# Performance work log

Hardware: AMD Instinct MI355X
Metric: run time of the kernel (lower is better)

The kernel has to match this reference:

```python
"""Hybrid bidirectional encoder block: parallel S5 state-space branch and short gated-convolution branch.

One trunk layer (DEPTH layers in general):
  xn = RMSNorm(h)
  [u, z_a, v, b, c, z_b, g_a, g_b] = xn @ W_in          (single combined input projection)
  branch A (S5, bidirectional): y = Re(C_fwd s_fwd) + Re(C_bwd s_bwd) + D*u ; y = GLU(gelu(y)) ; y_a = y * silu(z_a)
  branch B (short gated conv):  y_b = b * conv3_centred(c * v) * silu(z_b)
  merged = sigmoid(g_a) * (y_a @ W_branch_a) + sigmoid(g_b) * (y_b @ W_branch_b)
  h = h + merged @ W_out
final: RMSNorm(h)

Input x: (BATCH, SEQ, D_MODEL) float32.  Output: (BATCH, SEQ, D_MODEL).
"""
import math
import jax, jax.numpy as jnp
from jax import lax
import numpy as np

D_MODEL = 1024
BATCH = 8
SEQ = 4096
DEPTH = 1

D_SSM = D_MODEL
SSM_GROUP = 16
N_GROUPS = D_SSM // SSM_GROUP
STATE = 64
N_DIR = 2
DT_MIN = 1e-3
DT_MAX = 1e-1
D_CONV = D_MODEL
CONV_W = 3
EPS = 1e-6
SPLIT_SIZES = (D_SSM, D_SSM, D_CONV, D_CONV, D_CONV, D_CONV, D_MODEL, D_MODEL)
D_IN_PROJ = sum(SPLIT_SIZES)


def rmsnorm(x, g):
    xf = x.astype(jnp.float32)
    xf = xf * lax.rsqrt(jnp.mean(xf * xf, axis=-1, keepdims=True) + EPS)
    return (xf * g.astype(jnp.float32)).astype(x.dtype)


def cmul(ar, ai, br, bi):
    """Complex multiply with separate real / imaginary parts."""
    return ar * br - ai * bi, ar * bi + ai * br


def s5_scan(u, lam_re, lam_im, log_dt, b_re, b_im, c_re, c_im, reverse):
    """One direction of an S5 layer over groups.
    u: (B, L, G, H) float32; lam_*: (G, P); log_dt: (G,); b_*: (G, P, H); c_*: (G, H, P).
    Returns Re(C s_t): (B, L, G, H)."""
    lam_re = lam_re.astype(jnp.float32)
    lam_im = lam_im.astype(jnp.float32)
    dt = jnp.exp(log_dt.astype(jnp.float32))[:, None]
    mag = jnp.exp(lam_re * dt)
    ab_re, ab_im = mag * jnp.cos(lam_im * dt), mag * jnp.sin(lam_im * dt)
    den = lam_re * lam_re + lam_im * lam_im
    nr, ni = ab_re - 1.0, ab_im
    coef_re = (nr * lam_re + ni * lam_im) / den
    coef_im = (ni * lam_re - nr * lam_im) / den
    bb_re, bb_im = cmul(coef_re[..., None], coef_im[..., None],
                        b_re.astype(jnp.float32), b_im.astype(jnp.float32))
    bu_re = jnp.einsum('blgh,gph->blgp', u, bb_re)
    bu_im = jnp.einsum('blgh,gph->blgp', u, bb_im)
    a_re = jnp.broadcast_to(ab_re, bu_re.shape)
    a_im = jnp.broadcast_to(ab_im, bu_re.shape)

    def combine(e1, e2):
        a1r, a1i, b1r, b1i = e1
        a2r, a2i, b2r, b2i = e2
        ar, ai = cmul(a2r, a2i, a1r, a1i)
        tr, ti = cmul(a2r, a2i, b1r, b1i)
        return ar, ai, tr + b2r, ti + b2i

    _, _, s_re, s_im = lax.associative_scan(combine, (a_re, a_im, bu_re, bu_im),
                                            axis=1, reverse=reverse)
    return (jnp.einsum('blgp,ghp->blgh', s_re, c_re.astype(jnp.float32))
            - jnp.einsum('blgp,ghp->blgh', s_im, c_im.astype(jnp.float32)))


def setup_inputs(seed: int = 0) -> dict:
    key = jax.random.key(seed)
    ks = jax.random.split(key, 20)
    f32 = jnp.float32
    x = jax.random.normal(ks[0], (BATCH, SEQ, D_MODEL), f32)
    norm_g = 1.0 + 0.02 * jax.random.normal(ks[1], (DEPTH, D_MODEL), f32)
    w_in = jax.random.normal(ks[2], (DEPTH, D_MODEL, D_IN_PROJ), f32) * D_MODEL ** -0.5
    n = jnp.arange(STATE, dtype=f32)
    lam_re = -0.5 + 0.01 * jax.random.normal(ks[3], (DEPTH, N_DIR, N_GROUPS, STATE), f32)
    lam_im = math.pi * n + 0.01 * jax.random.normal(ks[4], (DEPTH, N_DIR, N_GROUPS, STATE), f32)
    log_dt = jax.random.uniform(ks[5], (DEPTH, N_DIR, N_GROUPS), f32,
                                minval=math.log(DT_MIN), maxval=math.log(DT_MAX))
    b_scale = (2.0 * SSM_GROUP) ** -0.5
    c_scale = (2.0 * STATE) ** -0.5
    ssm_b_re = jax.random.normal(ks[6], (DEPTH, N_DIR, N_GROUPS, STATE, SSM_GROUP), f32) * b_scale
    ssm_b_im = jax.random.normal(ks[7], (DEPTH, N_DIR, N_GROUPS, STATE, SSM_GROUP), f32) * b_scale
    ssm_c_re = jax.random.normal(ks[8], (DEPTH, N_DIR, N_GROUPS, SSM_GROUP, STATE), f32) * c_scale
    ssm_c_im = jax.random.normal(ks[9], (DEPTH, N_DIR, N_GROUPS, SSM_GROUP, STATE), f32) * c_scale
    ssm_d = jax.random.normal(ks[10], (DEPTH, D_SSM), f32)
    w_glu = jax.random.normal(ks[11], (DEPTH, D_SSM, D_SSM), f32) * D_SSM ** -0.5
    conv_w = jax.random.normal(ks[12], (DEPTH, CONV_W, D_CONV), f32) * CONV_W ** -0.5
    conv_b = 0.01 * jax.random.normal(ks[13], (DEPTH, D_CONV), f32)
    w_branch_a = jax.random.normal(ks[14], (DEPTH, D_SSM, D_MODEL), f32) * D_SSM ** -0.5
    w_branch_b = jax.random.normal(ks[15], (DEPTH, D_CONV, D_MODEL), f32) * D_CONV ** -0.5
    w_out = jax.random.normal(ks[16], (DEPTH, D_MODEL, D_MODEL), f32) * D_MODEL ** -0.5
    final_g = 1.0 + 0.02 * jax.random.normal(ks[17], (D_MODEL,), f32)
    return {"x": x, "norm_g": norm_g, "w_in": w_in, "lam_re": lam_re, "lam_im": lam_im,
            "log_dt": log_dt, "ssm_b_re": ssm_b_re, "ssm_b_im": ssm_b_im,
            "ssm_c_re": ssm_c_re, "ssm_c_im": ssm_c_im, "ssm_d": ssm_d, "w_glu": w_glu,
            "conv_w": conv_w, "conv_b": conv_b, "w_branch_a": w_branch_a,
            "w_branch_b": w_branch_b, "w_out": w_out, "final_g": final_g}


def reference(x, norm_g, w_in, lam_re, lam_im, log_dt, ssm_b_re, ssm_b_im, ssm_c_re,
              ssm_c_im, ssm_d, w_glu, conv_w, conv_b, w_branch_a, w_branch_b, w_out,
              final_g):
    B, L, _ = x.shape
    split_idx = [int(i) for i in np.cumsum(np.array(SPLIT_SIZES))[:-1]]
    h = x
    for layer in range(DEPTH):
        xn = rmsnorm(h, norm_g[layer])
        proj = jnp.einsum('bld,de->ble', xn, w_in[layer])
        u, z_a, v, b_g, c_g, z_b, g_a, g_b = jnp.split(proj, split_idx, axis=-1)

        uf = u.astype(jnp.float32).reshape(B, L, N_GROUPS, SSM_GROUP)
        y = ssm_d[layer].astype(jnp.float32).reshape(N_GROUPS, SSM_GROUP) * uf
        for d in range(N_DIR):
            y = y + s5_scan(uf, lam_re[layer, d], lam_im[layer, d], log_dt[layer, d],
                            ssm_b_re[layer, d], ssm_b_im[layer, d],
                            ssm_c_re[layer, d], ssm_c_im[layer, d], reverse=(d == 1))
        y = jax.nn.gelu(y.reshape(B, L, D_SSM).astype(x.dtype))
        y = y * jax.nn.sigmoid(jnp.einsum('ble,ef->blf', y, w_glu[layer]))
        y_a = y * jax.nn.silu(z_a)

        cv = c_g * v
        pad = (CONV_W - 1) // 2
        cvp = jnp.pad(cv, ((0, 0), (pad, CONV_W - 1 - pad), (0, 0)))
        conv = conv_b[layer]
        for k in range(CONV_W):
            conv = conv + cvp[:, k:k + L] * conv_w[layer, k]
        y_b = b_g * conv * jax.nn.silu(z_b)

        o_a = jnp.einsum('ble,ed->bld', y_a, w_branch_a[layer])
        o_b = jnp.einsum('ble,ed->bld', y_b, w_branch_b[layer])
        merged = jax.nn.sigmoid(g_a) * o_a + jax.nn.sigmoid(g_b) * o_b
        h = h + jnp.einsum('bld,de->ble', merged, w_out[layer])
    return rmsnorm(h, final_g)
```

## Files before the change

### kernel.hip

```cpp
#include <hip/hip_runtime.h>
#include <hip/hip_cooperative_groups.h>
#include <cstdio>
#include <cstdint>
namespace cg = cooperative_groups;
namespace pg8 {
#define PG8_LAS __attribute__((address_space(3)))
typedef unsigned short bf16_t;
typedef short bf16x8 __attribute__((ext_vector_type(8)));
typedef float f32x4 __attribute__((ext_vector_type(4)));
typedef unsigned u32x4 __attribute__((ext_vector_type(4)));
constexpr int BM = 256, BK = 64, HALF = 128, HTB = HALF * BK * 2  , STAGE_BYTES = 8 * HTB, NXCD = 8, WGM = 8;

__host__ __device__ __forceinline__ int lds_byte(int r, int c) { const int st = (r >> 4) * 2 + (c >> 5), rr = r & 15, cc = c & 31, ob = rr * 64 + cc * 2; return st * 1024 + (ob ^ (((ob >> 9) & 1) << 5)); }
__host__ __device__ __forceinline__ void stage_rc(int b, int& R, int& C) { const int st = b / 1024, sb = b % 1024, swz = sb ^ (((sb >> 9) & 1) << 5); R = (st >> 1) * 16 + swz / 64; C = (st & 1) * 32 + (swz % 64) / 2; }
__host__ __device__ __forceinline__ int perm32(int rho) { const int n = rho >> 4, i = rho & 15; return 8 * (i >> 2) + 4 * n + (i & 3); }

struct Unit { int pm, pn; };
struct Gemm { const bf16_t* A; const bf16_t* Bt; int lda, ldb, K; };

struct StaticOrder {
    int nM, nN, nwg, G, c;
    __host__ __device__ void init(int M, int N, int G_, int c_) { nM = M / BM; nN = N / BM; nwg = nM * nN; G = G_; c = c_; }
    __host__ __device__ bool next(int i, Unit& u) const {
        const long L = (long)i * G + c; if (L >= nwg) return false;
        int wgid = (int)L; { const int q = nwg / NXCD, r = nwg % NXCD, xcd = wgid % NXCD, off = wgid / NXCD; wgid = (xcd < r ? xcd * (q + 1) : r * (q + 1) + (xcd - r) * q) + off; }
        const int nig = WGM * nN, gid = wgid / nig, fm = gid * WGM, gsz = (nM - fm) < WGM ? (nM - fm) : WGM;
        u.pm = fm + ((wgid % nig) % gsz); u.pn = (wgid % nig) / gsz; return true;
    }
    __device__ __forceinline__ void a_ready(const Unit&) const {}
    __device__ __forceinline__ void done(const Unit&) const {}
};

template <class Epi, class Sched, bool ALIGN_EPI = false, bool SP2 = false>
__device__ __forceinline__ void gemm_phase(PG8_LAS unsigned char* lds, const Gemm g, const Sched& S, const Epi& E) {
    const int tid = threadIdx.x, wid = __builtin_amdgcn_readfirstlane(tid >> 6), lane = tid & 63, wr = wid >> 2, wc = wid & 3, fr = lane & 15, fq = lane >> 4;
    const int K = g.K, nt = K / BK;
    unsigned voffA[2], voffB[2];
#pragma unroll
    for (int i = 0; i < 2; ++i) { int R, C; stage_rc(tid * 16 + i * 8192, R, C); const int Rb = Epi::PERM ? ((R & ~31) + perm32(R & 31)) : R;
        voffA[i] = (unsigned)(R * g.lda + C) * 2u; voffB[i] = (unsigned)(Rb * g.ldb + C) * 2u; }
    const size_t kstep = (size_t)(BK * 2);
    const size_t hstepA = (size_t)HALF * g.lda * 2, hstepB = (size_t)HALF * g.ldb * 2;
    const size_t tstepA = 2 * hstepA, tstepB = 2 * hstepB;
    const unsigned ldsw = (unsigned)wid * 1024u;
    const int aoff = lds_byte(wr * 64 + fr, fq * 8), boff = lds_byte(wc * 32 + fr, fq * 8);
#define PG8_SA(b, h) (((b) * 2 + (h)) * HTB)
#define PG8_SB(b, h) ((4 + (b) * 2 + (h)) * HTB)
#define PG8_STAGE(bufoff, gbase, voff) do { _Pragma("unroll") for (int _i = 0; _i < 2; ++_i) \
        __builtin_amdgcn_global_load_lds((const unsigned*)((const char*)(gbase) + (voff)[_i]), (PG8_LAS unsigned*)(lds + (bufoff) + ldsw + _i * 8192), 16, 0, 0); } while (0)
#define PG8_LDA(dst, b, h) do { _Pragma("unroll") for (int m = 0; m < 4; ++m) _Pragma("unroll") for (int k = 0; k < 2; ++k) dst[m][k] = *(const PG8_LAS bf16x8*)(lds + PG8_SA(b, h) + aoff + m * 2048 + k * 1024); } while (0)
#define PG8_LDB(dst, b, h) do { _Pragma("unroll") for (int n = 0; n < 2; ++n) _Pragma("unroll") for (int k = 0; k < 2; ++k) dst[n][k] = *(const PG8_LAS bf16x8*)(lds + PG8_SB(b, h) + boff + n * 2048 + k * 1024); } while (0)
#define PG8_MMA(ai, bj, At, Bt) do { __builtin_amdgcn_s_setprio(1); _Pragma("unroll") for (int m = 0; m < 4; ++m) _Pragma("unroll") for (int n = 0; n < 2; ++n) _Pragma("unroll") for (int k = 0; k < 2; ++k) \
        acc[ai][bj][m][n] = __builtin_amdgcn_mfma_f32_16x16x32_bf16(Bt[n][k], At[m][k], acc[ai][bj][m][n], 0, 0, 0); __builtin_amdgcn_s_setprio(0); } while (0)
#define PG8_WAIT_V(n) asm volatile("s_waitcnt vmcnt(" #n ")" ::: "memory")
#define PG8_WAIT_L(n) asm volatile("s_waitcnt lgkmcnt(" #n ")" ::: "memory")
#define PG8_BAR __builtin_amdgcn_s_barrier()
#define PG8_SCHED __builtin_amdgcn_sched_barrier(0)
    Unit cur, nxt; int ui = 0;
    if (!S.next(0, cur)) return;
    f32x4 acc[2][2][4][2];
#pragma unroll
    for (int a = 0; a < 2; ++a)
#pragma unroll
        for (int b = 0; b < 2; ++b)
#pragma unroll
            for (int m = 0; m < 4; ++m)
#pragma unroll
                for (int n = 0; n < 2; ++n) acc[a][b][m][n] = (f32x4){0.f, 0.f, 0.f, 0.f};
    bf16x8 At[4][2], B0[2][2], B1[2][2];
    const char* cA = (const char*)g.A + (size_t)cur.pm * tstepA; const char* cB = (const char*)g.Bt + (size_t)cur.pn * tstepB;
    S.a_ready(cur);
    if constexpr (SP2) {
        PG8_STAGE(PG8_SB(0, 0), cB, voffB); PG8_STAGE(PG8_SB(0, 1), cB + hstepB, voffB); PG8_STAGE(PG8_SA(0, 0), cA, voffA); PG8_STAGE(PG8_SA(0, 1), cA + hstepA, voffA);
        if (wr == 1) PG8_BAR;
        PG8_WAIT_V(2); PG8_BAR;
        PG8_STAGE(PG8_SB(1, 0), cB + kstep, voffB); PG8_STAGE(PG8_SA(1, 0), cA + kstep, voffA); PG8_STAGE(PG8_SB(1, 1), cB + hstepB + kstep, voffB);
        PG8_WAIT_V(6); PG8_BAR;
    } else {
        PG8_STAGE(PG8_SB(0, 0), cB, voffB); PG8_STAGE(PG8_SA(0, 0), cA, voffA); PG8_STAGE(PG8_SB(0, 1), cB + hstepB, voffB); PG8_STAGE(PG8_SA(0, 1), cA + hstepA, voffA);
        if (wr == 1) PG8_BAR;
        PG8_WAIT_V(4); PG8_BAR;
        PG8_STAGE(PG8_SB(1, 0), cB + kstep, voffB); PG8_STAGE(PG8_SA(1, 0), cA + kstep, voffA); PG8_STAGE(PG8_SB(1, 1), cB + hstepB + kstep, voffB);
        PG8_WAIT_V(6); PG8_BAR;
    }
    for (;;) {
        const bool has_next = S.next(ui + 1, nxt);
        const char* nA = has_next ? (const char*)g.A + (size_t)nxt.pm * tstepA : cA; const char* nB = has_next ? (const char*)g.Bt + (size_t)nxt.pn * tstepB : cB;
        for (int t = 0; t < nt; t += 2) {
            const bool last = (t == nt - 2);
            const char* a1 = cA + (size_t)(t + 1) * kstep;
            const char* a2 = last ? nA : cA + (size_t)(t + 2) * kstep; const char* b2 = last ? nB : cB + (size_t)(t + 2) * kstep;
            const char* a3 = a2 + kstep; const char* b3 = b2 + kstep;
            if (last && has_next) S.a_ready(nxt);
            if constexpr (SP2) {
            PG8_LDB(B0, 0, 0); PG8_LDB(B1, 0, 1); PG8_SCHED; PG8_LDA(At, 0, 0); PG8_STAGE(PG8_SA(1, 1), a1 + hstepA, voffA);
            PG8_WAIT_V(8); PG8_WAIT_L(0); PG8_BAR; PG8_MMA(0, 0, At, B0); PG8_MMA(0, 1, At, B1); PG8_BAR; PG8_SCHED;
            PG8_LDA(At, 0, 1); PG8_STAGE(PG8_SB(0, 0), b2, voffB); PG8_STAGE(PG8_SB(0, 1), b2 + hstepB, voffB); PG8_STAGE(PG8_SA(0, 0), a2, voffA);
            PG8_WAIT_V(8); PG8_WAIT_L(0); PG8_BAR; PG8_MMA(1, 0, At, B0); PG8_MMA(1, 1, At, B1); PG8_BAR; PG8_SCHED;
            PG8_LDB(B0, 1, 0); PG8_LDB(B1, 1, 1); PG8_SCHED; PG8_LDA(At, 1, 0); PG8_STAGE(PG8_SA(0, 1), a2 + hstepA, voffA);
            PG8_WAIT_V(8); PG8_WAIT_L(0); PG8_BAR; PG8_MMA(0, 0, At, B0); PG8_MMA(0, 1, At, B1); PG8_BAR; PG8_SCHED;
            PG8_LDA(At, 1, 1); PG8_STAGE(PG8_SB(1, 0), b3, voffB); PG8_STAGE(PG8_SB(1, 1), b3 + hstepB, voffB); PG8_STAGE(PG8_SA(1, 0), a3, voffA);
            PG8_WAIT_V(8); PG8_WAIT_L(0); PG8_BAR; PG8_MMA(1, 0, At, B0); PG8_MMA(1, 1, At, B1); PG8_BAR; PG8_SCHED;
            } else {
            PG8_LDB(B0, 0, 0); PG8_SCHED; PG8_LDA(At, 0, 0); PG8_STAGE(PG8_SA(1, 1), a1 + hstepA, voffA);
            PG8_WAIT_L(8); PG8_BAR; PG8_WAIT_L(0); PG8_MMA(0, 0, At, B0); PG8_BAR; PG8_SCHED;
            PG8_LDB(B1, 0, 1); PG8_STAGE(PG8_SB(0, 0), b2, voffB);
            PG8_BAR; PG8_WAIT_L(0); PG8_MMA(0, 1, At, B1); PG8_BAR;
            PG8_LDA(At, 0, 1); PG8_STAGE(PG8_SA(0, 0), a2, voffA);
            PG8_BAR; PG8_WAIT_L(0); PG8_MMA(1, 0, At, B0); PG8_BAR; PG8_SCHED;
            PG8_STAGE(PG8_SB(0, 1), b2 + hstepB, voffB);
            PG8_WAIT_V(6); PG8_BAR; PG8_MMA(1, 1, At, B1); PG8_BAR;
            PG8_LDB(B0, 1, 0); PG8_SCHED; PG8_LDA(At, 1, 0); PG8_STAGE(PG8_SA(0, 1), a2 + hstepA, voffA);
            PG8_WAIT_L(8); PG8_BAR; PG8_WAIT_L(0); PG8_MMA(0, 0, At, B0); PG8_BAR; PG8_SCHED;
            PG8_LDB(B1, 1, 1); PG8_STAGE(PG8_SB(1, 0), b3, voffB);
            PG8_BAR; PG8_WAIT_L(0); PG8_MMA(0, 1, At, B1); PG8_BAR;
            PG8_LDA(At, 1, 1); PG8_STAGE(PG8_SA(1, 0), a3, voffA);
            PG8_BAR; PG8_WAIT_L(0); PG8_MMA(1, 0, At, B0); PG8_BAR; PG8_SCHED;
            PG8_STAGE(PG8_SB(1, 1), b3 + hstepB, voffB);
            PG8_WAIT_V(6); PG8_BAR; PG8_MMA(1, 1, At, B1); PG8_BAR;
            }
        }
        if constexpr (ALIGN_EPI) { if (wr == 0) PG8_BAR; }
        if constexpr (!Epi::AFTER_DRAIN) { E(acc, cur, wr, wc, fr, fq); S.done(cur); }
        if (!has_next) break;
#pragma unroll
        for (int a = 0; a < 2; ++a)
#pragma unroll
            for (int b = 0; b < 2; ++b)
#pragma unroll
                for (int m = 0; m < 4; ++m)
#pragma unroll
                    for (int n = 0; n < 2; ++n) acc[a][b][m][n] = (f32x4){0.f, 0.f, 0.f, 0.f};
        cur = nxt; cA = nA; cB = nB; ++ui;
        if constexpr (ALIGN_EPI) { if (wr == 1) PG8_BAR; }
    }
    PG8_WAIT_V(0);
    if constexpr (!ALIGN_EPI) { if (wr == 0) PG8_BAR; }
    PG8_BAR;
    if constexpr (Epi::AFTER_DRAIN) { E.fused(acc, cur, wr, wc, fr, fq, lds, wid, lane); S.done(cur); }
#undef PG8_SA
#undef PG8_SB
#undef PG8_STAGE
#undef PG8_LDA
#undef PG8_LDB
#undef PG8_MMA
#undef PG8_WAIT_V
#undef PG8_WAIT_L
#undef PG8_BAR
#undef PG8_SCHED
}
}
namespace pg8 {
typedef __bf16 bf16x2n __attribute__((ext_vector_type(2)));
typedef float f32x2n __attribute__((ext_vector_type(2)));
__device__ __forceinline__ unsigned cvt_pk_bf16(float lo, float hi) { const f32x2n v = {lo, hi}; const bf16x2n b = __builtin_convertvector(v, bf16x2n); return __builtin_bit_cast(unsigned, b); }
__device__ __forceinline__ float fsig(float x) { return __builtin_amdgcn_rcpf(1.0f + __builtin_amdgcn_exp2f(-1.44269504089f * x)); }
__device__ __forceinline__ float fsilu(float x) { return x * fsig(x); }
__device__ __forceinline__ float fgelu(float y) { return y * fsig(1.59576912161f * (y + 0.044715f * y * y * y)); }
__device__ __forceinline__ f32x4 vsig(f32x4 v) { return (f32x4){fsig(v[0]), fsig(v[1]), fsig(v[2]), fsig(v[3])}; }
__device__ __forceinline__ f32x4 vsilu(f32x4 v) { return (f32x4){fsilu(v[0]), fsilu(v[1]), fsilu(v[2]), fsilu(v[3])}; }
__device__ __forceinline__ f32x4 vgelu(f32x4 v) { return (f32x4){fgelu(v[0]), fgelu(v[1]), fgelu(v[2]), fgelu(v[3])}; }
__device__ __forceinline__ u32x4 pack8(f32x4 a, f32x4 b) { u32x4 w; w.x = cvt_pk_bf16(a[0], a[1]); w.y = cvt_pk_bf16(a[2], a[3]); w.z = cvt_pk_bf16(b[0], b[1]); w.w = cvt_pk_bf16(b[2], b[3]); return w; }
__device__ __forceinline__ void unpack8(u32x4 w, f32x4& a, f32x4& b) {
    a[0] = __uint_as_float(w.x << 16); a[1] = __uint_as_float(w.x & 0xffff0000u); a[2] = __uint_as_float(w.y << 16); a[3] = __uint_as_float(w.y & 0xffff0000u);
    b[0] = __uint_as_float(w.z << 16); b[1] = __uint_as_float(w.z & 0xffff0000u); b[2] = __uint_as_float(w.w << 16); b[3] = __uint_as_float(w.w & 0xffff0000u); }

struct EpiP1 {
    static constexpr bool PERM = true, AFTER_DRAIN = false;
    bf16_t *ACAT, *SZA, *CV, *BZ, *SGA, *SGB; int pn_off;
    __device__ __forceinline__ void operator()(const f32x4 (&acc)[2][2][4][2], const Unit& u, int wr, int wc, int fr, int fq) const {
        const int pn = u.pn + pn_off, row0 = u.pm * BM + wr * 64 + fr, cl = wc * 32 + 8 * fq;
        if (pn < 4) {
#pragma unroll
            for (int ai = 0; ai < 2; ++ai)
#pragma unroll
                for (int m = 0; m < 4; ++m) { const int r = row0 + ai * HALF + m * 16;
#pragma unroll
                    for (int bj = 0; bj < 2; ++bj) { const int col = pn * 256 + bj * HALF + cl, g = col >> 4, h0 = col & 15;
                        *(u32x4*)(ACAT + ((size_t)(g * 1024 + (r >> 5)) * 768 + (r & 31) * 16 + h0)) = pack8(acc[ai][bj][m][0], acc[ai][bj][m][1]); } }
        } else if (pn < 12) {
#pragma unroll
            for (int ai = 0; ai < 2; ++ai)
#pragma unroll
                for (int m = 0; m < 4; ++m) { bf16_t* rowp = CV + (size_t)(row0 + ai * HALF + m * 16) * 1024 + (pn - 4) * 128 + cl;
                    *(u32x4*)rowp = pack8(acc[ai][0][m][0] * acc[ai][1][m][0], acc[ai][0][m][1] * acc[ai][1][m][1]); }
        } else if (pn < 20) {
#pragma unroll
            for (int ai = 0; ai < 2; ++ai)
#pragma unroll
                for (int m = 0; m < 4; ++m) { bf16_t* rowp = BZ + (size_t)(row0 + ai * HALF + m * 16) * 1024 + (pn - 12) * 128 + cl;
                    *(u32x4*)rowp = pack8(acc[ai][0][m][0] * vsilu(acc[ai][1][m][0]), acc[ai][0][m][1] * vsilu(acc[ai][1][m][1])); }
        } else if (pn < 24) {
#pragma unroll
            for (int ai = 0; ai < 2; ++ai)
#pragma unroll
                for (int m = 0; m < 4; ++m) { bf16_t* rowp = SZA + (size_t)(row0 + ai * HALF + m * 16) * 1024 + (pn - 20) * 256 + cl;
#pragma unroll
                    for (int bj = 0; bj < 2; ++bj) *(u32x4*)(rowp + bj * HALF) = pack8(vsilu(acc[ai][bj][m][0]), vsilu(acc[ai][bj][m][1])); }
        } else {
            bf16_t* base = pn < 28 ? SGA + (pn - 24) * 256 : SGB + (pn - 28) * 256;
#pragma unroll
            for (int ai = 0; ai < 2; ++ai)
#pragma unroll
                for (int m = 0; m < 4; ++m) { bf16_t* rowp = base + (size_t)(row0 + ai * HALF + m * 16) * 1024 + cl;
#pragma unroll
                    for (int bj = 0; bj < 2; ++bj) *(u32x4*)(rowp + bj * HALF) = pack8(vsig(acc[ai][bj][m][0]), vsig(acc[ai][bj][m][1])); }
        }
    }
};
struct EpiE {
    static constexpr bool PERM = true, AFTER_DRAIN = false;
    bf16_t* E;
    __device__ __forceinline__ void operator()(const f32x4 (&acc)[2][2][4][2], const Unit& u, int wr, int wc, int fr, int fq) const {
        const int row0 = u.pm * BM + wr * 64 + fr, cl = wc * 32 + 8 * fq;
#pragma unroll
        for (int ai = 0; ai < 2; ++ai)
#pragma unroll
            for (int m = 0; m < 4; ++m) { bf16_t* rowp = E + (size_t)(row0 + ai * HALF + m * 16) * 256 + cl;
#pragma unroll
                for (int bj = 0; bj < 2; ++bj) *(u32x4*)(rowp + bj * HALF) = pack8(acc[ai][bj][m][0], acc[ai][bj][m][1]); }
    }
};
struct EpiY {
    static constexpr bool PERM = true, AFTER_DRAIN = false;
    bf16_t* GY;
    __device__ __forceinline__ void operator()(const f32x4 (&acc)[2][2][4][2], const Unit& u, int wr, int wc, int fr, int fq) const {
        const int g = u.pm >> 2, n0 = (u.pm & 3) * 256 + wr * 64 + fr, oc0 = (u.pn & 1) * 256 + wc * 32 + 8 * fq;
#pragma unroll
        for (int ai = 0; ai < 2; ++ai)
#pragma unroll
            for (int m = 0; m < 4; ++m) { const int n = n0 + ai * HALF + m * 16, b = n >> 7, c = n & 127;
#pragma unroll
                for (int bj = 0; bj < 2; ++bj) { const int oc = oc0 + bj * HALF, i = oc >> 4, h0 = oc & 15; const size_t tok = (size_t)b * 4096 + c * 32 + i;
                    *(u32x4*)(GY + tok * 1024 + g * 16 + h0) = pack8(vgelu(acc[ai][bj][m][0]), vgelu(acc[ai][bj][m][1])); } }
    }
};
struct EpiGLU {
    static constexpr bool PERM = true, AFTER_DRAIN = false;
    const bf16_t *GY, *SZA; bf16_t* YA;
    __device__ __forceinline__ void operator()(const f32x4 (&acc)[2][2][4][2], const Unit& u, int wr, int wc, int fr, int fq) const {
        const int row0 = u.pm * BM + wr * 64 + fr, col0 = u.pn * BM + wc * 32 + 8 * fq;
#pragma unroll
        for (int ai = 0; ai < 2; ++ai)
#pragma unroll
            for (int m = 0; m < 4; ++m) { const size_t off = (size_t)(row0 + ai * HALF + m * 16) * 1024 + col0;
#pragma unroll
                for (int bj = 0; bj < 2; ++bj) { f32x4 g0, g1, z0, z1; unpack8(*(const u32x4*)(GY + off + bj * HALF), g0, g1); unpack8(*(const u32x4*)(SZA + off + bj * HALF), z0, z1);
                    *(u32x4*)(YA + off + bj * HALF) = pack8(g0 * vsig(acc[ai][bj][m][0]) * z0, g1 * vsig(acc[ai][bj][m][1]) * z1); } }
    }
};
template <bool ADD> struct EpiGate {
    static constexpr bool PERM = true, AFTER_DRAIN = false;
    const bf16_t *SG, *PREV; bf16_t* O;
    __device__ __forceinline__ void operator()(const f32x4 (&acc)[2][2][4][2], const Unit& u, int wr, int wc, int fr, int fq) const {
        const int row0 = u.pm * BM + wr * 64 + fr, col0 = u.pn * BM + wc * 32 + 8 * fq;
#pragma unroll
        for (int ai = 0; ai < 2; ++ai)
#pragma unroll
            for (int m = 0; m < 4; ++m) { const size_t off = (size_t)(row0 + ai * HALF + m * 16) * 1024 + col0;
#pragma unroll
                for (int bj = 0; bj < 2; ++bj) { f32x4 s0, s1; unpack8(*(const u32x4*)(SG + off + bj * HALF), s0, s1);
                    f32x4 v0 = s0 * acc[ai][bj][m][0], v1 = s1 * acc[ai][bj][m][1];
                    if (ADD) { f32x4 p0, p1; unpack8(*(const u32x4*)(PREV + off + bj * HALF), p0, p1); v0 += p0; v1 += p1; }
                    *(u32x4*)(O + off + bj * HALF) = pack8(v0, v1); } }
    }
};
struct EpiOut {
    static constexpr bool PERM = false, AFTER_DRAIN = false;
    const float* X; float* O; float* SSQ;
    __device__ __forceinline__ void operator()(const f32x4 (&acc)[2][2][4][2], const Unit& u, int wr, int wc, int fr, int fq) const {
        const int row0 = u.pm * BM + wr * 64 + fr, col0 = u.pn * BM + wc * 32 + 4 * fq;
#pragma unroll
        for (int ai = 0; ai < 2; ++ai)
#pragma unroll
            for (int m = 0; m < 4; ++m) { const int r = row0 + ai * HALF + m * 16; const size_t off = (size_t)r * 1024 + col0; float s = 0.f;
#pragma unroll
                for (int bj = 0; bj < 2; ++bj)
#pragma unroll
                    for (int n = 0; n < 2; ++n) { const f32x4 h = *(const f32x4*)(X + off + bj * HALF + n * 16) + acc[ai][bj][m][n];
                        *(f32x4*)(O + off + bj * HALF + n * 16) = h; s += (h[0] * h[0] + h[1] * h[1]) + (h[2] * h[2] + h[3] * h[3]); }
                s += __shfl_xor(s, 16); s += __shfl_xor(s, 32);
                if (fq == 0) SSQ[(size_t)r * 16 + u.pn * 4 + wc] = s; }
    }
};
struct GroupOrder {
    int per_g, nj, total, G, c;
    __device__ __forceinline__ bool next(int i, Unit& u) const { const int L = i * G + c; if (L >= total) return false; const int g = L / per_g, rem = L - g * per_g, r = rem / nj, j = rem - r * nj; u.pm = g * 4 + r; u.pn = g * nj + j; return true; }
    __device__ __forceinline__ void a_ready(const Unit&) const {}
    __device__ __forceinline__ void done(const Unit&) const {}
};
}

namespace pg8 {
template <class Epi, class Sched>
__device__ __forceinline__ void gemm_phase_ref(const Gemm g, const Sched& S, const Epi& E) {
    const int tid = threadIdx.x, wid = __builtin_amdgcn_readfirstlane(tid >> 6), lane = tid & 63, wr = wid >> 2, wc = wid & 3, fr = lane & 15, fq = lane >> 4;
    Unit u;
    for (int ui = 0; S.next(ui, u); ++ui) {
        f32x4 acc[2][2][4][2];
#pragma unroll
        for (int a = 0; a < 2; ++a)
#pragma unroll
            for (int b = 0; b < 2; ++b)
#pragma unroll
                for (int m = 0; m < 4; ++m)
#pragma unroll
                    for (int n = 0; n < 2; ++n) acc[a][b][m][n] = (f32x4){0.f, 0.f, 0.f, 0.f};
        const bf16_t* Ab = g.A + (size_t)u.pm * 256 * g.lda + (size_t)(wr * 64 + fr) * g.lda;
        const bf16_t* Bb = g.Bt + (size_t)u.pn * 256 * g.ldb + (size_t)(wc * 32) * g.ldb;
        for (int k = 0; k < g.K; k += 8) {
#pragma unroll
            for (int ai = 0; ai < 2; ++ai) {
                f32x4 a0[4], a1[4];
#pragma unroll
                for (int m = 0; m < 4; ++m) unpack8(*(const u32x4*)(Ab + (size_t)(ai * 128 + m * 16) * g.lda + k), a0[m], a1[m]);
#pragma unroll
                for (int bj = 0; bj < 2; ++bj)
#pragma unroll
                    for (int n = 0; n < 2; ++n)
#pragma unroll
                        for (int e = 0; e < 4; ++e) {
                            const int col = bj * 128 + (Epi::PERM ? 8 * fq + 4 * n + e : 16 * n + 4 * fq + e);
                            f32x4 b0, b1; unpack8(*(const u32x4*)(Bb + (size_t)col * g.ldb + k), b0, b1);
#pragma unroll
                            for (int m = 0; m < 4; ++m) { const f32x4 p = a0[m] * b0 + a1[m] * b1; acc[ai][bj][m][n][e] += (p[0] + p[1]) + (p[2] + p[3]); }
                        }
                asm volatile("" ::: "memory");
            }
        }
        E(acc, u, wr, wc, fr, fq);
    }
}
}
#ifndef REFMASK
#define REFMASK 0x0
#endif
#define RUN_GEMM(PH, EPI, SCHED, g, S, Ep) do { if constexpr ((REFMASK >> (PH)) & 1) pg8::gemm_phase_ref<EPI, SCHED>(g, S, Ep); else pg8::gemm_phase<EPI, SCHED, true, true>(lds, g, S, Ep); } while (0)
constexpr int NWAVES = 8, NTHR = 512;
constexpr int M = 32768, D = 1024, SEQ = 4096, NIN = 8192, NG = 64, KA = 768;
constexpr float EPS = 1e-6f;
constexpr size_t MiB = 1u << 20;
constexpr size_t WS_BAR = 512 * 1024  , WS_AT = 0, WS_SSQ = 1 * MiB, WS_WIN = 4 * MiB, WS_WGLU = 20 * MiB, WS_WA = 22 * MiB, WS_WB = 24 * MiB, WS_WOUT = 26 * MiB, WS_PT = 28 * MiB, WS_MQT = 44 * MiB;
constexpr size_t WS_XN = 96 * MiB  , WS_ACAT = 160 * MiB  , WS_E = 256 * MiB  ;
constexpr size_t WS_CV = 288 * MiB  , WS_BZ = 352 * MiB  , WS_YB = 416 * MiB  , WS_END = 480 * MiB;
constexpr int LDS_BYTES = 147456;
#define LAS __attribute__((address_space(3)))
typedef unsigned short bf16;
typedef unsigned v4u __attribute__((ext_vector_type(4)));
typedef float f32x4 __attribute__((ext_vector_type(4)));
#define LDS_WAIT() asm volatile("s_waitcnt lgkmcnt(0)" ::: "memory")
__device__ __forceinline__ unsigned pk2(float lo, float hi) { return pg8::cvt_pk_bf16(lo, hi); }
__device__ __forceinline__ float wave_sum(float v) {
#pragma unroll
    for (int o = 1; o < 64; o <<= 1) v += __shfl_xor(v, o);
    return v;
}
__device__ __forceinline__ int win_src(int j) {
    const int pn = j >> 8, jj = j & 255;
    if (pn < 4) return pn * 256 + jj;
    if (pn < 12) { const int q = pn - 4; return jj < 128 ? 2048 + q * 128 + jj : 4096 + q * 128 + (jj - 128); }
    if (pn < 20) { const int q = pn - 12; return jj < 128 ? 3072 + q * 128 + jj : 5120 + q * 128 + (jj - 128); }
    if (pn < 24) return 1024 + (pn - 20) * 256 + jj;
    if (pn < 28) return 6144 + (pn - 24) * 256 + jj;
    return 7168 + (pn - 28) * 256 + jj;
}
__device__ __forceinline__ void p0_transpose_item(const float* W, int ldw, int src_col0, bf16* WT, int K, int dst_row0, int k0, LAS float* scr, int lane) {
#pragma unroll 8
    for (int i = 0; i < 32; ++i) { const int kk = 2 * i + (lane >> 5); scr[kk * 33 + (lane & 31)] = W[(size_t)(k0 + kk) * ldw + src_col0 + (lane & 31)]; }
    LDS_WAIT(); asm volatile("" ::: "memory");
    const int c = lane & 7;
#pragma unroll
    for (int j = 0; j < 4; ++j) { const int n = (lane >> 3) + 8 * j; const LAS float* s = scr + (8 * c) * 33 + n;
        v4u o; o.x = pk2(s[0 * 33], s[1 * 33]); o.y = pk2(s[2 * 33], s[3 * 33]); o.z = pk2(s[4 * 33], s[5 * 33]); o.w = pk2(s[6 * 33], s[7 * 33]);
        *(v4u*)(WT + (size_t)(dst_row0 + n) * K + k0 + 8 * c) = o; }
    LDS_WAIT(); asm volatile("" ::: "memory");
}
typedef __attribute__((address_space(1))) unsigned gu32;
#define XB_TMO      128
#define XB_XCNT(j)  (256  + 64 * (j))
#define XB_XSUB(j)  (1280 + 64 * (j))
#define XB_XGEN(j)  (2304 + 64 * (j))
#define XB_TOP      3328
#define XB_TOPGEN   3392
#define XCD_BAR_WORDS 3456
#define XB_SPIN_CAP (1u << 18)

__device__ __forceinline__ unsigned xb_ld(unsigned* p)              { return __hip_atomic_load(p, __ATOMIC_RELAXED, __HIP_MEMORY_SCOPE_AGENT); }
__device__ __forceinline__ unsigned xb_add(unsigned* p, unsigned v) { return __hip_atomic_fetch_add(p, v, __ATOMIC_RELAXED, __HIP_MEMORY_SCOPE_AGENT); }
__device__ __forceinline__ unsigned xb_xcc_id() { return (unsigned)__builtin_amdgcn_s_getreg((3 << 11) | 20) & 0xFu; }
#define XB_SPIN(cond, bar) do { unsigned _sp = 0; while (cond) { __builtin_amdgcn_s_sleep(1); \
    if ((++_sp & 255u) == 0u) { if (xb_ld(&(bar)[XB_TMO])) break; if (_sp > XB_SPIN_CAP) { atomicAdd(&(bar)[XB_TMO], 1u); break; } } } } while (0)

struct XcdBarrier {
    unsigned* bar; unsigned x;
    volatile LAS unsigned* st;
};

__device__ __forceinline__ XcdBarrier xcd_barrier_post(unsigned* bar, volatile LAS unsigned* st) {
    XcdBarrier b; b.bar = bar; b.x = xb_xcc_id(); b.st = st;
    if (threadIdx.x == 0) (void)xb_add(&bar[XB_XCNT(b.x)], 1u);
    return b;
}
__device__ __forceinline__ void xcd_barrier_complete(unsigned* bar, unsigned x, unsigned& nloc, unsigned& nx) {
    const unsigned G = gridDim.x * gridDim.y * gridDim.z;
    unsigned sum, cnt, mine, sp = 0u;
    for (;;) {
        sum = 0u; cnt = 0u; mine = 0u;
#pragma unroll
        for (unsigned j = 0; j < 16; ++j) { const unsigned c = xb_ld(&bar[XB_XCNT(j)]); sum += c; cnt += (c > 0u) ? 1u : 0u; mine = (j == x) ? c : mine; }
        if (sum == G) break;
        __builtin_amdgcn_s_sleep(1);
        if ((++sp & 255u) == 0u) { if (xb_ld(&bar[XB_TMO])) break; if (sp > XB_SPIN_CAP) { atomicAdd(&bar[XB_TMO], 1u); break; } }
    }
    nloc = mine > 0u ? mine : 1u; nx = cnt > 0u ? cnt : 1u;
}

__device__ __forceinline__ void xcd_barrier(const XcdBarrier& b) {
    asm volatile("s_waitcnt vmcnt(0)" ::: "memory");
    __syncthreads();
    if (threadIdx.x == 0) {
        unsigned* bar = b.bar;
        __builtin_amdgcn_s_waitcnt(0);
        unsigned nloc = b.st[0], nx = b.st[1];
        if (nloc == 0u) { xcd_barrier_complete(bar, b.x, nloc, nx); b.st[0] = nloc; b.st[1] = nx; }
        const unsigned old = xb_add(&bar[XB_XSUB(b.x)], 1u);
        const unsigned gen = old / nloc;
        if (old + 1u == (gen + 1u) * nloc) {
            __builtin_amdgcn_fence(__ATOMIC_RELEASE, "agent");
            asm volatile("s_waitcnt vmcnt(0)" ::: "memory");
            const unsigned og = xb_add(&bar[XB_TOP], 1u);
            const unsigned tg = og / nx;
            if (og + 1u == (tg + 1u) * nx) xb_add(&bar[XB_TOPGEN], 1u);
            else XB_SPIN(xb_ld(&bar[XB_TOPGEN]) == tg, bar);
            __builtin_amdgcn_fence(__ATOMIC_ACQUIRE, "agent");
            xb_add(&bar[XB_XGEN(b.x)], 1u);
            asm volatile("s_waitcnt vmcnt(0)" ::: "memory");
        } else {
            XB_SPIN(xb_ld(&bar[XB_XGEN(b.x)]) == gen, bar);
            __builtin_amdgcn_fence(__ATOMIC_ACQUIRE, "agent");
            asm volatile("s_waitcnt vmcnt(0)" ::: "memory");
        }
    }
    __syncthreads();
}

struct Args { const float* in[18]; float* out; unsigned char* ws; int ph_lo, ph_hi; };

__device__ __forceinline__ void p0_ssm_setup(const Args& a, LAS unsigned char* lds, int g, int q, int tid) {
    const float *lam_re = a.in[3], *lam_im = a.in[4], *log_dt = a.in[5], *b_re = a.in[6], *b_im = a.in[7], *c_re = a.in[8], *c_im = a.in[9], *ssm_d = a.in[10];
    LAS float* Apow = (LAS float*)lds;
    LAS float* Bb = Apow + 8704;
    LAS float* Cc = Bb + 4096;
    LAS float* Kt = Cc + 4096;
    bf16* MQt = (bf16*)(a.ws + WS_MQT); bf16* Pt = (bf16*)(a.ws + WS_PT); float* ATt = (float*)(a.ws + WS_AT);
    if (tid < 128) {
        const int dir = tid >> 6, p = tid & 63, gi = dir * 64 + g;
        const float dt = expf(log_dt[gi]), lr = lam_re[gi * 64 + p], li = lam_im[gi * 64 + p];
        const float mag = expf(lr * dt), th = li * dt, k = rintf(th * 0.15915494309f);
        float r = fmaf(-k, 6.2831854820251465f, th); r = fmaf(-k, -1.7484555e-7f, r);
        const float Ar = mag * cosf(r), Ai = mag * sinf(r);
        float pr = 1.f, pi = 0.f; const int base = (dir * 64 + p) * 34;
        for (int d = 0; d <= 32; ++d) { Apow[(base + d) * 2] = pr; Apow[(base + d) * 2 + 1] = pi; const float nr_ = pr * Ar - pi * Ai, ni_ = pr * Ai + pi * Ar; pr = nr_; pi = ni_; }
        const float den = lr * lr + li * li, nr = Ar - 1.0f, ni = Ai, cr = (nr * lr + ni * li) / den, ci = (ni * lr - nr * li) / den;
        for (int h = 0; h < 16; ++h) { const float br = b_re[(gi * 64 + p) * 16 + h], bi = b_im[(gi * 64 + p) * 16 + h];
            Bb[((dir * 64 + p) * 16 + h) * 2] = cr * br - ci * bi; Bb[((dir * 64 + p) * 16 + h) * 2 + 1] = cr * bi + ci * br; }
    }
    for (int idx = tid; idx < 2048; idx += NTHR) { const int dir = idx >> 10, rem = idx & 1023; Cc[idx * 2] = c_re[(dir * 64 + g) * 1024 + rem]; Cc[idx * 2 + 1] = c_im[(dir * 64 + g) * 1024 + rem]; }
    __syncthreads();
    {
        const int hh = tid & 255, h = hh >> 4, hp = hh & 15, dir = tid >> 8;
        float acc[32];
#pragma unroll
        for (int d = 0; d < 32; ++d) acc[d] = 0.f;
        for (int p = 0; p < 64; ++p) {
            const float Cr = Cc[((dir * 16 + h) * 64 + p) * 2], Ci = Cc[((dir * 16 + h) * 64 + p) * 2 + 1], Br = Bb[((dir * 64 + p) * 16 + hp) * 2], Bi = Bb[((dir * 64 + p) * 16 + hp) * 2 + 1];
            const float Wr = Cr * Br - Ci * Bi, Wi = Cr * Bi + Ci * Br;
            const LAS float* ap = Apow + (dir * 64 + p) * 68;
#pragma unroll
            for (int d = 0; d < 32; ++d) acc[d] += Wr * ap[2 * d] - Wi * ap[2 * d + 1];
        }
#pragma unroll
        for (int d = 0; d < 32; ++d) Kt[((dir * 32 + d) * 16 + h) * 16 + hp] = acc[d];
    }
    __syncthreads();
    for (int idx = tid; idx < 128 * 96; idx += NTHR) {
        const int rowl = idx / 96, ch = idx - rowl * 96, i = 8 * q + (rowl >> 4), h = rowl & 15;
        float v[8];
        if (ch < 64) {
            const int j = ch >> 1, h0 = (ch & 1) * 8;
            if (j != i) { const LAS float* src = Kt + (((j < i ? (i - j) : 32 + (j - i)) * 16 + h) * 16 + h0);
#pragma unroll
                for (int k = 0; k < 8; ++k) v[k] = src[k];
            } else { const LAS float* s0 = Kt + (h * 16 + h0); const LAS float* s1 = Kt + ((32 * 16 + h) * 16 + h0); const float dv = ssm_d[g * 16 + h];
#pragma unroll
                for (int k = 0; k < 8; ++k) v[k] = s0[k] + s1[k] + ((h0 + k) == h ? dv : 0.f);
            }
        } else {
            const int sc0 = (ch - 64) * 8, dir = sc0 >> 7, p0 = (sc0 & 127) >> 1, e = dir ? 32 - i : i + 1;
#pragma unroll
            for (int k = 0; k < 4; ++k) { const int p = p0 + k; const float Ar = Apow[((dir * 64 + p) * 34 + e) * 2], Ai = Apow[((dir * 64 + p) * 34 + e) * 2 + 1];
                const float Cr = Cc[((dir * 16 + h) * 64 + p) * 2], Ci = Cc[((dir * 16 + h) * 64 + p) * 2 + 1];
                v[2 * k] = Cr * Ar - Ci * Ai; v[2 * k + 1] = -(Cr * Ai + Ci * Ar); }
        }
        v4u o; o.x = pk2(v[0], v[1]); o.y = pk2(v[2], v[3]); o.z = pk2(v[4], v[5]); o.w = pk2(v[6], v[7]);
        *(v4u*)(MQt + ((size_t)(g * 512 + i * 16 + h) * KA + ch * 8)) = o;
    }
    for (int idx = tid; idx < 64 * 64; idx += NTHR) {
        const int scl = idx >> 6, ch = idx & 63, sc = 64 * q + scl, dir = sc >> 7, p = (sc & 127) >> 1, ri = sc & 1, j = ch >> 1, h0 = (ch & 1) * 8, e = dir ? j : 31 - j;
        const float Ar = Apow[((dir * 64 + p) * 34 + e) * 2], Ai = Apow[((dir * 64 + p) * 34 + e) * 2 + 1];
        float v[8];
#pragma unroll
        for (int k = 0; k < 8; ++k) { const float Br = Bb[((dir * 64 + p) * 16 + h0 + k) * 2], Bi = Bb[((dir * 64 + p) * 16 + h0 + k) * 2 + 1]; v[k] = ri ? (Ar * Bi + Ai * Br) : (Ar * Br - Ai * Bi); }
        v4u o; o.x = pk2(v[0], v[1]); o.y = pk2(v[2], v[3]); o.z = pk2(v[4], v[5]); o.w = pk2(v[6], v[7]);
        *(v4u*)(Pt + ((size_t)(g * 256 + sc) * 512 + ch * 8)) = o;
    }
    if (q == 0 && tid < 128) { const int dir = tid >> 6, p = tid & 63; ATt[((g * 2 + dir) * 64 + p) * 2] = Apow[((dir * 64 + p) * 34 + 32) * 2]; ATt[((g * 2 + dir) * 64 + p) * 2 + 1] = Apow[((dir * 64 + p) * 34 + 32) * 2 + 1]; }
    __syncthreads();
}

__global__ void __launch_bounds__(NTHR, 2) s5conv_fwd(Args a) {
    extern __shared__ __attribute__((aligned(16))) unsigned char lds_raw[];
    LAS unsigned char* lds = (LAS unsigned char*)lds_raw;
    cg::grid_group grid = cg::this_grid();
    const int tid = threadIdx.x, lane = tid & 63, wave = __builtin_amdgcn_readfirstlane(tid >> 6);
    const int G = gridDim.x, bx = blockIdx.x;
    const int gw = bx * NWAVES + wave, NGW = G * NWAVES;
    unsigned char* ws = a.ws;
    bf16 *WinT = (bf16*)(ws + WS_WIN), *WgluT = (bf16*)(ws + WS_WGLU), *WaT = (bf16*)(ws + WS_WA), *WbT = (bf16*)(ws + WS_WB), *WoutT = (bf16*)(ws + WS_WOUT);
    bf16 *Pt = (bf16*)(ws + WS_PT), *MQt = (bf16*)(ws + WS_MQT), *XN = (bf16*)(ws + WS_XN), *YA = (bf16*)(ws + WS_XN), *MG = (bf16*)(ws + WS_XN), *ACAT = (bf16*)(ws + WS_ACAT), *E = (bf16*)(ws + WS_E);
    bf16 *SZA = (bf16*)(ws + WS_ACAT), *SGB = (bf16*)(ws + WS_ACAT + 64 * MiB), *CV = (bf16*)(ws + WS_CV), *GY = (bf16*)(ws + WS_CV), *OA = (bf16*)(ws + WS_CV), *BZ = (bf16*)(ws + WS_BZ), *SGA = (bf16*)(ws + WS_BZ), *YB = (bf16*)(ws + WS_YB);
    float* SSQ = (float*)(ws + WS_SSQ);
    const int lo = a.ph_lo, hi = a.ph_hi;
    volatile LAS unsigned* MISC = (volatile LAS unsigned*)(lds + 140000);
    if (tid < 2) MISC[tid] = 0u;
    __syncthreads();
    XcdBarrier xbar = xcd_barrier_post((unsigned*)(ws + WS_BAR), MISC);
#define IN(k) (lo <= (k) && (k) < hi)
#define SEAM(k) do { if (IN(k) && IN((k) + 1)) { if ((k) == 0) grid.sync(); else xcd_barrier(xbar); } } while (0)

    if (IN(0)) {
        for (int u = bx; u < NG * 4; u += G) p0_ssm_setup(a, lds, u >> 2, u & 3, tid);
        LAS float* scr = (LAS float*)(lds + wave * 16384);
        for (int it = gw; it < 4096 + 4 * 512; it += NGW) {
            if (it < 4096) { const int kb = it >> 8, nb = it & 255; p0_transpose_item(a.in[2], NIN, win_src(nb * 32), WinT, D, nb * 32, kb * 64, scr, lane); }
            else { const int r = it - 4096, w = r >> 9, kb = (r & 511) >> 5, nb = r & 31;
                const float* W = w == 0 ? a.in[11] : w == 1 ? a.in[14] : w == 2 ? a.in[15] : a.in[16]; bf16* WT = w == 0 ? WgluT : w == 1 ? WaT : w == 2 ? WbT : WoutT;
                p0_transpose_item(W, D, nb * 32, WT, D, nb * 32, kb * 64, scr, lane); }
        }
        const float* ng = a.in[1];
        f32x4 gv[4];
#pragma unroll
        for (int j = 0; j < 4; ++j) gv[j] = *((const f32x4*)ng + lane + 64 * j);
        for (int m = gw; m < M; m += NGW) {
            const f32x4* xr = (const f32x4*)(a.in[0] + (size_t)m * D) + lane; f32x4 v[4]; float s = 0.f;
#pragma unroll
            for (int j = 0; j < 4; ++j) { v[j] = xr[64 * j]; s += (v[j].x * v[j].x + v[j].y * v[j].y) + (v[j].z * v[j].z + v[j].w * v[j].w); }
            const float rs = 1.0f / sqrtf(wave_sum(s) * (1.f / D) + EPS);
            unsigned long long* o8 = (unsigned long long*)(XN + (size_t)m * D) + lane;
#pragma unroll
            for (int j = 0; j < 4; ++j) { const f32x4 t = v[j] * rs * gv[j]; o8[64 * j] = (unsigned long long)pk2(t.x, t.y) | ((unsigned long long)pk2(t.z, t.w) << 32); }
        }
    }
    SEAM(0);
    if (IN(1)) {
        pg8::Gemm g{XN, WinT, D, D, D}; pg8::StaticOrder S; S.init(M, 20 * 256, G, bx);
        pg8::EpiP1 Ep{ACAT, SZA, CV, BZ, SGA, SGB, 0};
        RUN_GEMM(1, pg8::EpiP1, pg8::StaticOrder, g, S, Ep);
    }
    SEAM(1);
    if (IN(2)) {
        pg8::Gemm g{ACAT, Pt, KA, 512, 512}; pg8::GroupOrder S{4, 1, NG * 4, G, bx};
        pg8::EpiE Ep{E};
        RUN_GEMM(2, pg8::EpiE, pg8::GroupOrder, g, S, Ep);
    }
    SEAM(2);
    if (IN(3)) {
        const float* ATt = (const float*)(ws + WS_AT);
        if (wave < 4) for (int w = bx * 4 + wave; w < NG * 8 * 2; w += G * 4) {
            const int g = w >> 4, b = (w >> 1) & 7, dir = w & 1, p = lane;
            const float ar = ATt[((g * 2 + dir) * 64 + p) * 2], ai = ATt[((g * 2 + dir) * 64 + p) * 2 + 1];
            const size_t n0 = (size_t)g * 1024 + b * 128;
            const unsigned* __restrict__ Ep = (const unsigned*)(E + n0 * 256 + dir * 128) + p;
            unsigned* __restrict__ Sp = (unsigned*)(ACAT + n0 * KA + 512 + dir * 128) + p;
            float sr = 0.f, si = 0.f;
            Sp[dir ? (size_t)127 * 384 : 0] = 0u;
            for (int k0 = 0; k0 < 128; k0 += 16) {
                unsigned e[16];
#pragma unroll
                for (int i = 0; i < 16; ++i) { const int k = k0 + i, c = dir ? 127 - k : k; e[i] = (k < 127) ? Ep[(size_t)c * 128] : 0u; }
#pragma unroll
                for (int i = 0; i < 16; ++i) { const int k = k0 + i, c = dir ? 127 - k : k;
                    if (k < 127) { const float er = __uint_as_float(e[i] << 16), ei = __uint_as_float(e[i] & 0xffff0000u);
                        const float nr = ar * sr - ai * si + er, ni = ar * si + ai * sr + ei; sr = nr; si = ni; Sp[(size_t)(dir ? c - 1 : c + 1) * 384] = pk2(sr, si); } }
            }
        }
        {
            const int gt = bx * NTHR + tid, ch = gt & 127; const float *cw = a.in[12], *cb = a.in[13];
            f32x4 w0[2], w1[2], w2[2], bb[2];
#pragma unroll
            for (int k = 0; k < 2; ++k) { w0[k] = *(const f32x4*)(cw + ch * 8 + 4 * k); w1[k] = *(const f32x4*)(cw + D + ch * 8 + 4 * k); w2[k] = *(const f32x4*)(cw + 2 * D + ch * 8 + 4 * k); bb[k] = *(const f32x4*)(cb + ch * 8 + 4 * k); }
            for (int it = gt; it < M * 128; it += G * NTHR) {
                const int r = it >> 7, t = r & (SEQ - 1); const size_t off = (size_t)r * D + ch * 8;
                f32x4 c0a, c0b, c1a, c1b, c2a, c2b, za, zb;
                const v4u zero = (v4u){0u, 0u, 0u, 0u};
                pg8::unpack8(t > 0 ? *(const v4u*)(CV + off - D) : zero, c0a, c0b); pg8::unpack8(*(const v4u*)(CV + off), c1a, c1b); pg8::unpack8(t < SEQ - 1 ? *(const v4u*)(CV + off + D) : zero, c2a, c2b);
                pg8::unpack8(*(const v4u*)(BZ + off), za, zb);
                const f32x4 ya = za * (bb[0] + w0[0] * c0a + w1[0] * c1a + w2[0] * c2a), yb = zb * (bb[1] + w0[1] * c0b + w1[1] * c1b + w2[1] * c2b);
                *(v4u*)(YB + off) = pg8::pack8(ya, yb);
            }
        }
    }
    SEAM(3);
    if (IN(4)) {
        pg8::Gemm g{ACAT, MQt, KA, KA, KA}; pg8::GroupOrder S{8, 2, NG * 8, G, bx};
        pg8::EpiY Ep{GY};
        RUN_GEMM(4, pg8::EpiY, pg8::GroupOrder, g, S, Ep);
    }
    SEAM(4);
    if (IN(5)) {
        pg8::Gemm g{XN, WinT + (size_t)20 * 256 * D, D, D, D}; pg8::StaticOrder S; S.init(M, 12 * 256, G, bx);
        pg8::EpiP1 Ep{ACAT, SZA, CV, BZ, SGA, SGB, 20};
        RUN_GEMM(5, pg8::EpiP1, pg8::StaticOrder, g, S, Ep);
    }
    SEAM(5);
    if (IN(6)) {
        pg8::Gemm g{GY, WgluT, D, D, D}; pg8::StaticOrder S; S.init(M, D, G, bx);
        pg8::EpiGLU Ep{GY, SZA, YA};
        RUN_GEMM(6, pg8::EpiGLU, pg8::StaticOrder, g, S, Ep);
    }
    SEAM(6);
    if (IN(7)) {
        pg8::Gemm g{YA, WaT, D, D, D}; pg8::StaticOrder S; S.init(M, D, G, bx);
        pg8::EpiGate<false> Ep{SGA, nullptr, OA};
        RUN_GEMM(7, pg8::EpiGate<false>, pg8::StaticOrder, g, S, Ep);
    }
    SEAM(7);
    if (IN(8)) {
        pg8::Gemm g{YB, WbT, D, D, D}; pg8::StaticOrder S; S.init(M, D, G, bx);
        pg8::EpiGate<true> Ep{SGB, OA, MG};
        RUN_GEMM(8, pg8::EpiGate<true>, pg8::StaticOrder, g, S, Ep);
    }
    SEAM(8);
    if (IN(9)) {
        pg8::Gemm g{MG, WoutT, D, D, D}; pg8::StaticOrder S; S.init(M, D, G, bx);
        pg8::EpiOut Ep{a.in[0], a.out, SSQ};
        RUN_GEMM(9, pg8::EpiOut, pg8::StaticOrder, g, S, Ep);
    }
    SEAM(9);
    if (IN(10)) {
        const float* fg = a.in[17];
        f32x4 gv[4];
#pragma unroll
        for (int j = 0; j < 4; ++j) gv[j] = *((const f32x4*)fg + lane + 64 * j);
        for (int m = gw; m < M; m += NGW) {
            float s = SSQ[(size_t)m * 16 + (lane & 15)];
            s += __shfl_xor(s, 1); s += __shfl_xor(s, 2); s += __shfl_xor(s, 4); s += __shfl_xor(s, 8);
            const float rs = 1.0f / sqrtf(s * (1.f / D) + EPS);
            f32x4* hr = (f32x4*)(a.out + (size_t)m * D) + lane;
#pragma unroll
            for (int j = 0; j < 4; ++j) hr[64 * j] = hr[64 * j] * rs * gv[j];
        }
    }
#undef IN
#undef SEAM
}

#ifndef MK_PER_PHASE
#define MK_PER_PHASE 0
#endif
constexpr int N_PHASES = 11;
extern "C" void kernel_launch(void* const* d_in, const int* in_sizes, int n_in, void* d_out, int out_size, void* d_ws, size_t ws_size, hipStream_t stream) {
    static int grid = 0;
    if (grid == 0) {
        if (n_in != 18 || in_sizes[0] != M * D || out_size != M * D || ws_size < WS_END) { fprintf(stderr, "kernel_launch: unexpected shapes (n_in %d, in0 %d, out %d, ws %zu)\n", n_in, n_in > 0 ? in_sizes[0] : -1, out_size, ws_size); grid = -1; return; }
        int dev = 0, cus = 0, per_cu = 0;
        if (hipGetDevice(&dev) != hipSuccess || hipDeviceGetAttribute(&cus, hipDeviceAttributeMultiprocessorCount, dev) != hipSuccess) { grid = -1; return; }
        if (hipFuncSetAttribute((const void*)s5conv_fwd, hipFuncAttributeMaxDynamicSharedMemorySize, LDS_BYTES) != hipSuccess) { fprintf(stderr, "kernel_launch: hipFuncSetAttribute failed\n"); grid = -1; return; }
        if (hipOccupancyMaxActiveBlocksPerMultiprocessor(&per_cu, (const void*)s5conv_fwd, NTHR, LDS_BYTES) != hipSuccess || per_cu < 1) { fprintf(stderr, "kernel_launch: occupancy query says %d\n", per_cu); per_cu = 1; }
        (void)hipGetLastError();
        grid = cus * 1;
    }
    if (grid < 0) return;
    Args a{};
    for (int i = 0; i < 18; ++i) a.in[i] = (const float*)d_in[i];
    a.out = (float*)d_out; a.ws = (unsigned char*)d_ws;
#if MK_PER_PHASE
    for (int ph = 0; ph < N_PHASES; ++ph) { a.ph_lo = ph; a.ph_hi = ph + 1; hipLaunchKernelGGL(s5conv_fwd, dim3(grid), dim3(NTHR), LDS_BYTES, stream, a); }
#else
    a.ph_lo = 0; a.ph_hi = N_PHASES;
    if (hipMemsetAsync((char*)d_ws + WS_BAR, 0, XCD_BAR_WORDS * 4, stream) != hipSuccess) { fprintf(stderr, "kernel_launch: memset of the barrier words failed\n"); return; }
    void* args[] = {&a};
    hipError_t e = hipLaunchCooperativeKernel((const void*)s5conv_fwd, dim3(grid), dim3(NTHR), args, LDS_BYTES, stream);
    if (e != hipSuccess) fprintf(stderr, "kernel_launch: cooperative launch failed: %s (grid %d)\n", hipGetErrorString(e), grid);
#endif
}
```

Measured before the change: 1.173 ms.

## Fuse branch-A and branch-B projection GEMMs into one accumulating pass

The two branch projection GEMMs (y_a@W_a and y_b@W_b) become one phase. Each output tile runs a pair of units that share the accumulator: the first scales by sigmoid(g_a)/sigmoid(g_b), and the second adds the branch-B product and multiplies by sigmoid(g_b). This drops the OA intermediate round-trip and one grid-wide phase barrier. Alongside this, the gate epilogue stores the ratio and sigmoid directly, and the RMSNorm, conv and weight-transpose loops batch several rows of loads to raise memory-level parallelism. The fused path relies on the ratio being numerically safe when sigmoid(g_a) is small relative to the bf16 range.

Result: no change. 1.151 ms (-1.8%).

```diff
diff --git a/kernel.hip b/kernel.hip
--- a/kernel.hip
+++ b/kernel.hip
@@ -15,7 +15,7 @@
 __host__ __device__ __forceinline__ void stage_rc(int b, int& R, int& C) { const int st = b / 1024, sb = b % 1024, swz = sb ^ (((sb >> 9) & 1) << 5); R = (st >> 1) * 16 + swz / 64; C = (st & 1) * 32 + (swz % 64) / 2; }
 __host__ __device__ __forceinline__ int perm32(int rho) { const int n = rho >> 4, i = rho & 15; return 8 * (i >> 2) + 4 * n + (i & 3); }
 
-struct Unit { int pm, pn; };
+struct Unit { int pm, pn, kind; };
 struct Gemm { const bf16_t* A; const bf16_t* Bt; int lda, ldb, K; };
 
 struct StaticOrder {
@@ -25,10 +25,13 @@
         const long L = (long)i * G + c; if (L >= nwg) return false;
         int wgid = (int)L; { const int q = nwg / NXCD, r = nwg % NXCD, xcd = wgid % NXCD, off = wgid / NXCD; wgid = (xcd < r ? xcd * (q + 1) : r * (q + 1) + (xcd - r) * q) + off; }
         const int nig = WGM * nN, gid = wgid / nig, fm = gid * WGM, gsz = (nM - fm) < WGM ? (nM - fm) : WGM;
-        u.pm = fm + ((wgid % nig) % gsz); u.pn = (wgid % nig) / gsz; return true;
+        u.pm = fm + ((wgid % nig) % gsz); u.pn = (wgid % nig) / gsz; u.kind = 0; return true;
     }
     __device__ __forceinline__ void a_ready(const Unit&) const {}
     __device__ __forceinline__ void done(const Unit&) const {}
+    __device__ __forceinline__ const char* abase(const Gemm& g, const Unit& u) const { return (const char*)g.A + (size_t)u.pm * 512 * g.lda; }
+    __device__ __forceinline__ const char* bbase(const Gemm& g, const Unit& u) const { return (const char*)g.Bt + (size_t)u.pn * 512 * g.ldb; }
+    __device__ __forceinline__ bool keep(const Unit&) const { return false; }
 };
 
 template <class Epi, class Sched, bool ALIGN_EPI = false, bool SP2 = false>
@@ -41,7 +44,6 @@
         voffA[i] = (unsigned)(R * g.lda + C) * 2u; voffB[i] = (unsigned)(Rb * g.ldb + C) * 2u; }
     const size_t kstep = (size_t)(BK * 2);
     const size_t hstepA = (size_t)HALF * g.lda * 2, hstepB = (size_t)HALF * g.ldb * 2;
-    const size_t tstepA = 2 * hstepA, tstepB = 2 * hstepB;
     const unsigned ldsw = (unsigned)wid * 1024u;
     const int aoff = lds_byte(wr * 64 + fr, fq * 8), boff = lds_byte(wc * 32 + fr, fq * 8);
 #define PG8_SA(b, h) (((b) * 2 + (h)) * HTB)
@@ -68,7 +70,7 @@
 #pragma unroll
                 for (int n = 0; n < 2; ++n) acc[a][b][m][n] = (f32x4){0.f, 0.f, 0.f, 0.f};
     bf16x8 At[4][2], B0[2][2], B1[2][2];
-    const char* cA = (const char*)g.A + (size_t)cur.pm * tstepA; const char* cB = (const char*)g.Bt + (size_t)cur.pn * tstepB;
+    const char* cA = S.abase(g, cur); const char* cB = S.bbase(g, cur);
     S.a_ready(cur);
     if constexpr (SP2) {
         PG8_STAGE(PG8_SB(0, 0), cB, voffB); PG8_STAGE(PG8_SB(0, 1), cB + hstepB, voffB); PG8_STAGE(PG8_SA(0, 0), cA, voffA); PG8_STAGE(PG8_SA(0, 1), cA + hstepA, voffA);
@@ -85,7 +87,7 @@
     }
     for (;;) {
         const bool has_next = S.next(ui + 1, nxt);
-        const char* nA = has_next ? (const char*)g.A + (size_t)nxt.pm * tstepA : cA; const char* nB = has_next ? (const char*)g.Bt + (size_t)nxt.pn * tstepB : cB;
+        const char* nA = has_next ? S.abase(g, nxt) : cA; const char* nB = has_next ? S.bbase(g, nxt) : cB;
         for (int t = 0; t < nt; t += 2) {
             const bool last = (t == nt - 2);
             const char* a1 = cA + (size_t)(t + 1) * kstep;
@@ -123,6 +125,7 @@
         if constexpr (ALIGN_EPI) { if (wr == 0) PG8_BAR; }
         if constexpr (!Epi::AFTER_DRAIN) { E(acc, cur, wr, wc, fr, fq); S.done(cur); }
         if (!has_next) break;
+        if (!S.keep(cur)) {
 #pragma unroll
         for (int a = 0; a < 2; ++a)
 #pragma unroll
@@ -131,6 +134,7 @@
                 for (int m = 0; m < 4; ++m)
 #pragma unroll
                     for (int n = 0; n < 2; ++n) acc[a][b][m][n] = (f32x4){0.f, 0.f, 0.f, 0.f};
+        }
         cur = nxt; cA = nA; cB = nB; ++ui;
         if constexpr (ALIGN_EPI) { if (wr == 1) PG8_BAR; }
     }
@@ -168,7 +172,7 @@
 struct EpiP1 {
     static constexpr bool PERM = true, AFTER_DRAIN = false;
     bf16_t *ACAT, *SZA, *CV, *BZ, *SGA, *SGB; int pn_off;
-    __device__ __forceinline__ void operator()(const f32x4 (&acc)[2][2][4][2], const Unit& u, int wr, int wc, int fr, int fq) const {
+    __device__ __forceinline__ void operator()(f32x4 (&acc)[2][2][4][2], const Unit& u, int wr, int wc, int fr, int fq) const {
         const int pn = u.pn + pn_off, row0 = u.pm * BM + wr * 64 + fr, cl = wc * 32 + 8 * fq;
         if (pn < 4) {
 #pragma unroll
@@ -198,20 +202,23 @@
 #pragma unroll
                     for (int bj = 0; bj < 2; ++bj) *(u32x4*)(rowp + bj * HALF) = pack8(vsilu(acc[ai][bj][m][0]), vsilu(acc[ai][bj][m][1])); }
         } else {
-            bf16_t* base = pn < 28 ? SGA + (pn - 24) * 256 : SGB + (pn - 28) * 256;
 #pragma unroll
             for (int ai = 0; ai < 2; ++ai)
 #pragma unroll
-                for (int m = 0; m < 4; ++m) { bf16_t* rowp = base + (size_t)(row0 + ai * HALF + m * 16) * 1024 + cl;
-#pragma unroll
-                    for (int bj = 0; bj < 2; ++bj) *(u32x4*)(rowp + bj * HALF) = pack8(vsig(acc[ai][bj][m][0]), vsig(acc[ai][bj][m][1])); }
+                for (int m = 0; m < 4; ++m) { const size_t off = (size_t)(row0 + ai * HALF + m * 16) * 1024 + (pn - 24) * 128 + cl; f32x4 rr[2], sb[2];
+#pragma unroll
+                    for (int n = 0; n < 2; ++n)
+#pragma unroll
+                        for (int e = 0; e < 4; ++e) { const float ea = __builtin_amdgcn_exp2f(-1.44269504089f * acc[ai][0][m][n][e]), eb = __builtin_amdgcn_exp2f(-1.44269504089f * acc[ai][1][m][n][e]);
+                            sb[n][e] = __builtin_amdgcn_rcpf(1.0f + eb); rr[n][e] = (1.0f + eb) * __builtin_amdgcn_rcpf(1.0f + ea); }
+                    *(u32x4*)(SGA + off) = pack8(rr[0], rr[1]); *(u32x4*)(SGB + off) = pack8(sb[0], sb[1]); }
         }
     }
 };
 struct EpiE {
     static constexpr bool PERM = true, AFTER_DRAIN = false;
     bf16_t* E;
-    __device__ __forceinline__ void operator()(const f32x4 (&acc)[2][2][4][2], const Unit& u, int wr, int wc, int fr, int fq) const {
+    __device__ __forceinline__ void operator()(f32x4 (&acc)[2][2][4][2], const Unit& u, int wr, int wc, int fr, int fq) const {
         const int row0 = u.pm * BM + wr * 64 + fr, cl = wc * 32 + 8 * fq;
 #pragma unroll
         for (int ai = 0; ai < 2; ++ai)
@@ -224,7 +231,7 @@
 struct EpiY {
     static constexpr bool PERM = true, AFTER_DRAIN = false;
     bf16_t* GY;
-    __device__ __forceinline__ void operator()(const f32x4 (&acc)[2][2][4][2], const Unit& u, int wr, int wc, int fr, int fq) const {
+    __device__ __forceinline__ void operator()(f32x4 (&acc)[2][2][4][2], const Unit& u, int wr, int wc, int fr, int fq) const {
         const int g = u.pm >> 2, n0 = (u.pm & 3) * 256 + wr * 64 + fr, oc0 = (u.pn & 1) * 256 + wc * 32 + 8 * fq;
 #pragma unroll
         for (int ai = 0; ai < 2; ++ai)
@@ -238,7 +245,7 @@
 struct EpiGLU {
     static constexpr bool PERM = true, AFTER_DRAIN = false;
     const bf16_t *GY, *SZA; bf16_t* YA;
-    __device__ __forceinline__ void operator()(const f32x4 (&acc)[2][2][4][2], const Unit& u, int wr, int wc, int fr, int fq) const {
+    __device__ __forceinline__ void operator()(f32x4 (&acc)[2][2][4][2], const Unit& u, int wr, int wc, int fr, int fq) const {
         const int row0 = u.pm * BM + wr * 64 + fr, col0 = u.pn * BM + wc * 32 + 8 * fq;
 #pragma unroll
         for (int ai = 0; ai < 2; ++ai)
@@ -249,26 +256,42 @@
                     *(u32x4*)(YA + off + bj * HALF) = pack8(g0 * vsig(acc[ai][bj][m][0]) * z0, g1 * vsig(acc[ai][bj][m][1]) * z1); } }
     }
 };
-template <bool ADD> struct EpiGate {
+struct EpiPair {
     static constexpr bool PERM = true, AFTER_DRAIN = false;
-    const bf16_t *SG, *PREV; bf16_t* O;
-    __device__ __forceinline__ void operator()(const f32x4 (&acc)[2][2][4][2], const Unit& u, int wr, int wc, int fr, int fq) const {
+    const bf16_t *RG, *SGB; bf16_t* MG;
+    __device__ __forceinline__ void operator()(f32x4 (&acc)[2][2][4][2], const Unit& u, int wr, int wc, int fr, int fq) const {
         const int row0 = u.pm * BM + wr * 64 + fr, col0 = u.pn * BM + wc * 32 + 8 * fq;
-#pragma unroll
-        for (int ai = 0; ai < 2; ++ai)
-#pragma unroll
-            for (int m = 0; m < 4; ++m) { const size_t off = (size_t)(row0 + ai * HALF + m * 16) * 1024 + col0;
-#pragma unroll
-                for (int bj = 0; bj < 2; ++bj) { f32x4 s0, s1; unpack8(*(const u32x4*)(SG + off + bj * HALF), s0, s1);
-                    f32x4 v0 = s0 * acc[ai][bj][m][0], v1 = s1 * acc[ai][bj][m][1];
-                    if (ADD) { f32x4 p0, p1; unpack8(*(const u32x4*)(PREV + off + bj * HALF), p0, p1); v0 += p0; v1 += p1; }
-                    *(u32x4*)(O + off + bj * HALF) = pack8(v0, v1); } }
-    }
+        if (u.kind == 0) {
+#pragma unroll
+            for (int ai = 0; ai < 2; ++ai)
+#pragma unroll
+                for (int m = 0; m < 4; ++m) { const size_t off = (size_t)(row0 + ai * HALF + m * 16) * 1024 + col0;
+#pragma unroll
+                    for (int bj = 0; bj < 2; ++bj) { f32x4 s0, s1; unpack8(*(const u32x4*)(RG + off + bj * HALF), s0, s1); acc[ai][bj][m][0] *= s0; acc[ai][bj][m][1] *= s1; } }
+        } else {
+#pragma unroll
+            for (int ai = 0; ai < 2; ++ai)
+#pragma unroll
+                for (int m = 0; m < 4; ++m) { const size_t off = (size_t)(row0 + ai * HALF + m * 16) * 1024 + col0;
+#pragma unroll
+                    for (int bj = 0; bj < 2; ++bj) { f32x4 s0, s1; unpack8(*(const u32x4*)(SGB + off + bj * HALF), s0, s1);
+                        *(u32x4*)(MG + off + bj * HALF) = pack8(s0 * acc[ai][bj][m][0], s1 * acc[ai][bj][m][1]); } }
+        }
+    }
+};
+struct PairOrder {
+    StaticOrder so; const bf16_t *A1, *B1;
+    __device__ __forceinline__ bool next(int i, Unit& u) const { const bool ok = so.next(i >> 1, u); u.kind = i & 1; return ok; }
+    __device__ __forceinline__ void a_ready(const Unit&) const {}
+    __device__ __forceinline__ void done(const Unit&) const {}
+    __device__ __forceinline__ const char* abase(const Gemm& g, const Unit& u) const { return (const char*)(u.kind ? A1 : g.A) + (size_t)u.pm * 512 * g.lda; }
+    __device__ __forceinline__ const char* bbase(const Gemm& g, const Unit& u) const { return (const char*)(u.kind ? B1 : g.Bt) + (size_t)u.pn * 512 * g.ldb; }
+    __device__ __forceinline__ bool keep(const Unit& u) const { return u.kind == 0; }
 };
 struct EpiOut {
     static constexpr bool PERM = false, AFTER_DRAIN = false;
     const float* X; float* O; float* SSQ;
-    __device__ __forceinline__ void operator()(const f32x4 (&acc)[2][2][4][2], const Unit& u, int wr, int wc, int fr, int fq) const {
+    __device__ __forceinline__ void operator()(f32x4 (&acc)[2][2][4][2], const Unit& u, int wr, int wc, int fr, int fq) const {
         const int row0 = u.pm * BM + wr * 64 + fr, col0 = u.pn * BM + wc * 32 + 4 * fq;
 #pragma unroll
         for (int ai = 0; ai < 2; ++ai)
@@ -285,57 +308,19 @@
 };
 struct GroupOrder {
     int per_g, nj, total, G, c;
-    __device__ __forceinline__ bool next(int i, Unit& u) const { const int L = i * G + c; if (L >= total) return false; const int g = L / per_g, rem = L - g * per_g, r = rem / nj, j = rem - r * nj; u.pm = g * 4 + r; u.pn = g * nj + j; return true; }
+    __device__ __forceinline__ bool next(int i, Unit& u) const { const int L = i * G + c; if (L >= total) return false; const int g = L / per_g, rem = L - g * per_g, r = rem / nj, j = rem - r * nj; u.pm = g * 4 + r; u.pn = g * nj + j; u.kind = 0; return true; }
     __device__ __forceinline__ void a_ready(const Unit&) const {}
     __device__ __forceinline__ void done(const Unit&) const {}
-};
-}
-
-namespace pg8 {
-template <class Epi, class Sched>
-__device__ __forceinline__ void gemm_phase_ref(const Gemm g, const Sched& S, const Epi& E) {
-    const int tid = threadIdx.x, wid = __builtin_amdgcn_readfirstlane(tid >> 6), lane = tid & 63, wr = wid >> 2, wc = wid & 3, fr = lane & 15, fq = lane >> 4;
-    Unit u;
-    for (int ui = 0; S.next(ui, u); ++ui) {
-        f32x4 acc[2][2][4][2];
-#pragma unroll
-        for (int a = 0; a < 2; ++a)
-#pragma unroll
-            for (int b = 0; b < 2; ++b)
-#pragma unroll
-                for (int m = 0; m < 4; ++m)
-#pragma unroll
-                    for (int n = 0; n < 2; ++n) acc[a][b][m][n] = (f32x4){0.f, 0.f, 0.f, 0.f};
-        const bf16_t* Ab = g.A + (size_t)u.pm * 256 * g.lda + (size_t)(wr * 64 + fr) * g.lda;
-        const bf16_t* Bb = g.Bt + (size_t)u.pn * 256 * g.ldb + (size_t)(wc * 32) * g.ldb;
-        for (int k = 0; k < g.K; k += 8) {
-#pragma unroll
-            for (int ai = 0; ai < 2; ++ai) {
-                f32x4 a0[4], a1[4];
-#pragma unroll
-                for (int m = 0; m < 4; ++m) unpack8(*(const u32x4*)(Ab + (size_t)(ai * 128 + m * 16) * g.lda + k), a0[m], a1[m]);
-#pragma unroll
-                for (int bj = 0; bj < 2; ++bj)
-#pragma unroll
-                    for (int n = 0; n < 2; ++n)
-#pragma unroll
-                        for (int e = 0; e < 4; ++e) {
-                            const int col = bj * 128 + (Epi::PERM ? 8 * fq + 4 * n + e : 16 * n + 4 * fq + e);
-                            f32x4 b0, b1; unpack8(*(const u32x4*)(Bb + (size_t)col * g.ldb + k), b0, b1);
-#pragma unroll
-                            for (int m = 0; m < 4; ++m) { const f32x4 p = a0[m] * b0 + a1[m] * b1; acc[ai][bj][m][n][e] += (p[0] + p[1]) + (p[2] + p[3]); }
-                        }
-                asm volatile("" ::: "memory");
-            }
-        }
-        E(acc, u, wr, wc, fr, fq);
-    }
-}
-}
+    __device__ __forceinline__ const char* abase(const Gemm& g, const Unit& u) const { return (const char*)g.A + (size_t)u.pm * 512 * g.lda; }
+    __device__ __forceinline__ const char* bbase(const Gemm& g, const Unit& u) const { return (const char*)g.Bt + (size_t)u.pn * 512 * g.ldb; }
+    __device__ __forceinline__ bool keep(const Unit&) const { return false; }
+};
+}
+
 #ifndef REFMASK
 #define REFMASK 0x0
 #endif
-#define RUN_GEMM(PH, EPI, SCHED, g, S, Ep) do { if constexpr ((REFMASK >> (PH)) & 1) pg8::gemm_phase_ref<EPI, SCHED>(g, S, Ep); else pg8::gemm_phase<EPI, SCHED, true, true>(lds, g, S, Ep); } while (0)
+#define RUN_GEMM(PH, EPI, SCHED, g, S, Ep) pg8::gemm_phase<EPI, SCHED, true, true>(lds, g, S, Ep)
 constexpr int NWAVES = 8, NTHR = 512;
 constexpr int M = 32768, D = 1024, SEQ = 4096, NIN = 8192, NG = 64, KA = 768;
 constexpr float EPS = 1e-6f;
@@ -361,12 +346,14 @@
     if (pn < 12) { const int q = pn - 4; return jj < 128 ? 2048 + q * 128 + jj : 4096 + q * 128 + (jj - 128); }
     if (pn < 20) { const int q = pn - 12; return jj < 128 ? 3072 + q * 128 + jj : 5120 + q * 128 + (jj - 128); }
     if (pn < 24) return 1024 + (pn - 20) * 256 + jj;
-    if (pn < 28) return 6144 + (pn - 24) * 256 + jj;
-    return 7168 + (pn - 28) * 256 + jj;
+    { const int q = pn - 24; return jj < 128 ? 6144 + q * 128 + jj : 7168 + q * 128 + (jj - 128); }
 }
 __device__ __forceinline__ void p0_transpose_item(const float* W, int ldw, int src_col0, bf16* WT, int K, int dst_row0, int k0, LAS float* scr, int lane) {
-#pragma unroll 8
-    for (int i = 0; i < 32; ++i) { const int kk = 2 * i + (lane >> 5); scr[kk * 33 + (lane & 31)] = W[(size_t)(k0 + kk) * ldw + src_col0 + (lane & 31)]; }
+    float tv[32];
+#pragma unroll
+    for (int i = 0; i < 32; ++i) tv[i] = W[(size_t)(k0 + 2 * i + (lane >> 5)) * ldw + src_col0 + (lane & 31)];
+#pragma unroll
+    for (int i = 0; i < 32; ++i) scr[(2 * i + (lane >> 5)) * 33 + (lane & 31)] = tv[i];
     LDS_WAIT(); asm volatile("" ::: "memory");
     const int c = lane & 7;
 #pragma unroll
@@ -527,8 +514,8 @@
     const int gw = bx * NWAVES + wave, NGW = G * NWAVES;
     unsigned char* ws = a.ws;
     bf16 *WinT = (bf16*)(ws + WS_WIN), *WgluT = (bf16*)(ws + WS_WGLU), *WaT = (bf16*)(ws + WS_WA), *WbT = (bf16*)(ws + WS_WB), *WoutT = (bf16*)(ws + WS_WOUT);
-    bf16 *Pt = (bf16*)(ws + WS_PT), *MQt = (bf16*)(ws + WS_MQT), *XN = (bf16*)(ws + WS_XN), *YA = (bf16*)(ws + WS_XN), *MG = (bf16*)(ws + WS_XN), *ACAT = (bf16*)(ws + WS_ACAT), *E = (bf16*)(ws + WS_E);
-    bf16 *SZA = (bf16*)(ws + WS_ACAT), *SGB = (bf16*)(ws + WS_ACAT + 64 * MiB), *CV = (bf16*)(ws + WS_CV), *GY = (bf16*)(ws + WS_CV), *OA = (bf16*)(ws + WS_CV), *BZ = (bf16*)(ws + WS_BZ), *SGA = (bf16*)(ws + WS_BZ), *YB = (bf16*)(ws + WS_YB);
+    bf16 *Pt = (bf16*)(ws + WS_PT), *MQt = (bf16*)(ws + WS_MQT), *XN = (bf16*)(ws + WS_XN), *YA = (bf16*)(ws + WS_XN), *ACAT = (bf16*)(ws + WS_ACAT), *E = (bf16*)(ws + WS_E);
+    bf16 *SZA = (bf16*)(ws + WS_ACAT), *SGB = (bf16*)(ws + WS_ACAT + 64 * MiB), *CV = (bf16*)(ws + WS_CV), *GY = (bf16*)(ws + WS_CV), *MG = (bf16*)(ws + WS_CV), *BZ = (bf16*)(ws + WS_BZ), *SGA = (bf16*)(ws + WS_BZ), *YB = (bf16*)(ws + WS_YB);
     float* SSQ = (float*)(ws + WS_SSQ);
     const int lo = a.ph_lo, hi = a.ph_hi;
     volatile LAS unsigned* MISC = (volatile LAS unsigned*)(lds + 140000);
@@ -551,14 +538,26 @@
         f32x4 gv[4];
 #pragma unroll
         for (int j = 0; j < 4; ++j) gv[j] = *((const f32x4*)ng + lane + 64 * j);
-        for (int m = gw; m < M; m += NGW) {
-            const f32x4* xr = (const f32x4*)(a.in[0] + (size_t)m * D) + lane; f32x4 v[4]; float s = 0.f;
-#pragma unroll
-            for (int j = 0; j < 4; ++j) { v[j] = xr[64 * j]; s += (v[j].x * v[j].x + v[j].y * v[j].y) + (v[j].z * v[j].z + v[j].w * v[j].w); }
-            const float rs = 1.0f / sqrtf(wave_sum(s) * (1.f / D) + EPS);
-            unsigned long long* o8 = (unsigned long long*)(XN + (size_t)m * D) + lane;
-#pragma unroll
-            for (int j = 0; j < 4; ++j) { const f32x4 t = v[j] * rs * gv[j]; o8[64 * j] = (unsigned long long)pk2(t.x, t.y) | ((unsigned long long)pk2(t.z, t.w) << 32); }
+        for (int m0 = gw * 4; m0 < M; m0 += NGW * 4) {
+            f32x4 v[4][4]; float sq[4];
+#pragma unroll
+            for (int r = 0; r < 4; ++r) { const f32x4* xr = (const f32x4*)(a.in[0] + (size_t)(m0 + r) * D) + lane;
+#pragma unroll
+                for (int j = 0; j < 4; ++j) v[r][j] = xr[64 * j]; }
+#pragma unroll
+            for (int r = 0; r < 4; ++r) { float t = 0.f;
+#pragma unroll
+                for (int j = 0; j < 4; ++j) t += (v[r][j].x * v[r][j].x + v[r][j].y * v[r][j].y) + (v[r][j].z * v[r][j].z + v[r][j].w * v[r][j].w);
+                sq[r] = t; }
+#pragma unroll
+            for (int o = 1; o < 64; o <<= 1) {
+#pragma unroll
+                for (int r = 0; r < 4; ++r) sq[r] += __shfl_xor(sq[r], o); }
+#pragma unroll
+            for (int r = 0; r < 4; ++r) { const float rs = 1.0f / sqrtf(sq[r] * (1.f / D) + EPS);
+                unsigned long long* o8 = (unsigned long long*)(XN + (size_t)(m0 + r) * D) + lane;
+#pragma unroll
+                for (int j = 0; j < 4; ++j) { const f32x4 t = v[r][j] * rs * gv[j]; o8[64 * j] = (unsigned long long)pk2(t.x, t.y) | ((unsigned long long)pk2(t.z, t.w) << 32); } }
         }
     }
     SEAM(0);
@@ -599,14 +598,18 @@
             f32x4 w0[2], w1[2], w2[2], bb[2];
 #pragma unroll
             for (int k = 0; k < 2; ++k) { w0[k] = *(const f32x4*)(cw + ch * 8 + 4 * k); w1[k] = *(const f32x4*)(cw + D + ch * 8 + 4 * k); w2[k] = *(const f32x4*)(cw + 2 * D + ch * 8 + 4 * k); bb[k] = *(const f32x4*)(cb + ch * 8 + 4 * k); }
-            for (int it = gt; it < M * 128; it += G * NTHR) {
-                const int r = it >> 7, t = r & (SEQ - 1); const size_t off = (size_t)r * D + ch * 8;
-                f32x4 c0a, c0b, c1a, c1b, c2a, c2b, za, zb;
+            for (int it0 = gt; it0 < M * 128; it0 += 4 * G * NTHR) {
+                v4u q0[4], q1[4], q2[4], qz[4];
                 const v4u zero = (v4u){0u, 0u, 0u, 0u};
-                pg8::unpack8(t > 0 ? *(const v4u*)(CV + off - D) : zero, c0a, c0b); pg8::unpack8(*(const v4u*)(CV + off), c1a, c1b); pg8::unpack8(t < SEQ - 1 ? *(const v4u*)(CV + off + D) : zero, c2a, c2b);
-                pg8::unpack8(*(const v4u*)(BZ + off), za, zb);
-                const f32x4 ya = za * (bb[0] + w0[0] * c0a + w1[0] * c1a + w2[0] * c2a), yb = zb * (bb[1] + w0[1] * c0b + w1[1] * c1b + w2[1] * c2b);
-                *(v4u*)(YB + off) = pg8::pack8(ya, yb);
+#pragma unroll
+                for (int u = 0; u < 4; ++u) { const int it = it0 + u * G * NTHR, r = it >> 7, t = r & (SEQ - 1); const size_t off = (size_t)r * D + ch * 8;
+                    q0[u] = t > 0 ? *(const v4u*)(CV + off - D) : zero; q1[u] = *(const v4u*)(CV + off); q2[u] = t < SEQ - 1 ? *(const v4u*)(CV + off + D) : zero; qz[u] = *(const v4u*)(BZ + off); }
+#pragma unroll
+                for (int u = 0; u < 4; ++u) { const int it = it0 + u * G * NTHR, r = it >> 7; const size_t off = (size_t)r * D + ch * 8;
+                    f32x4 c0a, c0b, c1a, c1b, c2a, c2b, za, zb;
+                    pg8::unpack8(q0[u], c0a, c0b); pg8::unpack8(q1[u], c1a, c1b); pg8::unpack8(q2[u], c2a, c2b); pg8::unpack8(qz[u], za, zb);
+                    const f32x4 ya = za * (bb[0] + w0[0] * c0a + w1[0] * c1a + w2[0] * c2a), yb = zb * (bb[1] + w0[1] * c0b + w1[1] * c1b + w2[1] * c2b);
+                    *(v4u*)(YB + off) = pg8::pack8(ya, yb); }
             }
         }
     }
@@ -630,35 +633,36 @@
     }
     SEAM(6);
     if (IN(7)) {
-        pg8::Gemm g{YA, WaT, D, D, D}; pg8::StaticOrder S; S.init(M, D, G, bx);
-        pg8::EpiGate<false> Ep{SGA, nullptr, OA};
-        RUN_GEMM(7, pg8::EpiGate<false>, pg8::StaticOrder, g, S, Ep);
+        pg8::Gemm g{YA, WaT, D, D, D}; pg8::PairOrder S; S.so.init(M, D, G, bx); S.A1 = YB; S.B1 = WbT;
+        pg8::EpiPair Ep{SGA  , SGB, MG};
+        RUN_GEMM(7, pg8::EpiPair, pg8::PairOrder, g, S, Ep);
     }
     SEAM(7);
     if (IN(8)) {
-        pg8::Gemm g{YB, WbT, D, D, D}; pg8::StaticOrder S; S.init(M, D, G, bx);
-        pg8::EpiGate<true> Ep{SGB, OA, MG};
-        RUN_GEMM(8, pg8::EpiGate<true>, pg8::StaticOrder, g, S, Ep);
+        pg8::Gemm g{MG, WoutT, D, D, D}; pg8::StaticOrder S; S.init(M, D, G, bx);
+        pg8::EpiOut Ep{a.in[0], a.out, SSQ};
+        RUN_GEMM(8, pg8::EpiOut, pg8::StaticOrder, g, S, Ep);
     }
     SEAM(8);
     if (IN(9)) {
-        pg8::Gemm g{MG, WoutT, D, D, D}; pg8::StaticOrder S; S.init(M, D, G, bx);
-        pg8::EpiOut Ep{a.in[0], a.out, SSQ};
-        RUN_GEMM(9, pg8::EpiOut, pg8::StaticOrder, g, S, Ep);
-    }
-    SEAM(9);
-    if (IN(10)) {
         const float* fg = a.in[17];
         f32x4 gv[4];
 #pragma unroll
         for (int j = 0; j < 4; ++j) gv[j] = *((const f32x4*)fg + lane + 64 * j);
-        for (int m = gw; m < M; m += NGW) {
-            float s = SSQ[(size_t)m * 16 + (lane & 15)];
-            s += __shfl_xor(s, 1); s += __shfl_xor(s, 2); s += __shfl_xor(s, 4); s += __shfl_xor(s, 8);
-            const float rs = 1.0f / sqrtf(s * (1.f / D) + EPS);
-            f32x4* hr = (f32x4*)(a.out + (size_t)m * D) + lane;
-#pragma unroll
-            for (int j = 0; j < 4; ++j) hr[64 * j] = hr[64 * j] * rs * gv[j];
+        for (int m0 = gw * 4; m0 < M; m0 += NGW * 4) {
+            f32x4 v[4][4]; float sq[4];
+#pragma unroll
+            for (int r = 0; r < 4; ++r) { sq[r] = SSQ[(size_t)(m0 + r) * 16 + (lane & 15)]; const f32x4* hr = (const f32x4*)(a.out + (size_t)(m0 + r) * D) + lane;
+#pragma unroll
+                for (int j = 0; j < 4; ++j) v[r][j] = hr[64 * j]; }
+#pragma unroll
+            for (int o = 1; o < 16; o <<= 1) {
+#pragma unroll
+                for (int r = 0; r < 4; ++r) sq[r] += __shfl_xor(sq[r], o); }
+#pragma unroll
+            for (int r = 0; r < 4; ++r) { const float rs = 1.0f / sqrtf(sq[r] * (1.f / D) + EPS); f32x4* hr = (f32x4*)(a.out + (size_t)(m0 + r) * D) + lane;
+#pragma unroll
+                for (int j = 0; j < 4; ++j) hr[64 * j] = v[r][j] * rs * gv[j]; }
         }
     }
 #undef IN
@@ -668,7 +672,7 @@
 #ifndef MK_PER_PHASE
 #define MK_PER_PHASE 0
 #endif
-constexpr int N_PHASES = 11;
+constexpr int N_PHASES = 10;
 extern "C" void kernel_launch(void* const* d_in, const int* in_sizes, int n_in, void* d_out, int out_size, void* d_ws, size_t ws_size, hipStream_t stream) {
     static int grid = 0;
     if (grid == 0) {
```
